# Kernel optimization log

Hardware: AMD Instinct MI355X
Metric: run time of the kernel (lower is better)

## Reference

```python
"""One inference step of a hybrid decoder trunk (Hymba-style parallel head groups: S5 diagonal SSM group + short gated convolution group) with macaron half-step SwiGLU FFNs, for two request groups sharing one set of weights.

Inputs:
  x_prompt      (BATCH, SEQ, D_MODEL)          new sequences, positions 0..SEQ-1
  x_sample      (DEC_BATCH, DEC_SEQ, D_MODEL)  new tokens at positions PAST_LEN..PAST_LEN+DEC_SEQ-1
  state_ssm_re  (DEPTH, DEC_BATCH, N_SSM_GROUPS, SSM_STATE)  real part of carried S5 state
  state_ssm_im  (DEPTH, DEC_BATCH, N_SSM_GROUPS, SSM_STATE)  imaginary part of carried S5 state
  state_conv    (DEPTH, DEC_BATCH, CONV_K-1, CONV_WIDTH)     last CONV_K-1 conv input rows
  followed by the per-layer weights (leading DEPTH axis) and final_norm (D_MODEL,).

Output tuple:
  (y_prompt (BATCH, SEQ, D_MODEL),
   y_sample (DEC_BATCH, DEC_SEQ, D_MODEL),
   new_ssm_re_prompt (DEPTH, BATCH, N_SSM_GROUPS, SSM_STATE),
   new_ssm_im_prompt (DEPTH, BATCH, N_SSM_GROUPS, SSM_STATE),
   new_conv_prompt   (DEPTH, BATCH, CONV_K-1, CONV_WIDTH),
   new_ssm_re_sample (DEPTH, DEC_BATCH, N_SSM_GROUPS, SSM_STATE),
   new_ssm_im_sample (DEPTH, DEC_BATCH, N_SSM_GROUPS, SSM_STATE),
   new_conv_sample   (DEPTH, DEC_BATCH, CONV_K-1, CONV_WIDTH))
"""
import math
import jax, jax.numpy as jnp
from jax import lax

D_MODEL = 1024
BATCH = 8
SEQ = 2048
DEPTH = 1
DEC_BATCH = 128
DEC_SEQ = 1

MIX_WIDTH = D_MODEL
SSM_WIDTH = MIX_WIDTH // 2
CONV_WIDTH = MIX_WIDTH - SSM_WIDTH
SSM_GROUP = 16
N_SSM_GROUPS = SSM_WIDTH // SSM_GROUP
SSM_STATE = 64
CONV_K = 3
D_FF = 2816
IN_PROJ_WIDTH = SSM_WIDTH + 3 * CONV_WIDTH
EPS = 1e-6
DT_MIN = 1e-3
DT_MAX = 1e-1


def rmsnorm(x, g):
    xf = x.astype(jnp.float32)
    r = lax.rsqrt(jnp.mean(xf * xf, axis=-1, keepdims=True) + EPS)
    return (xf * r * g.astype(jnp.float32)).astype(x.dtype)


def swiglu(x, w_gate, w_up, w_down):
    return (jax.nn.silu(x @ w_gate) * (x @ w_up)) @ w_down


def s5_discretize(lam_re, lam_im, log_dt, b_re, b_im):
    f32 = jnp.float32
    dt = jnp.exp(log_dt.astype(f32))[:, None]
    lr = lam_re.astype(f32)
    li = lam_im.astype(f32)
    mag = jnp.exp(lr * dt)
    ab_re = mag * jnp.cos(li * dt)
    ab_im = mag * jnp.sin(li * dt)
    den = lr * lr + li * li
    nr = ab_re - 1.0
    ni = ab_im
    coef_re = ((nr * lr + ni * li) / den)[..., None]
    coef_im = ((ni * lr - nr * li) / den)[..., None]
    br = b_re.astype(f32)
    bi = b_im.astype(f32)
    bb_re = coef_re * br - coef_im * bi
    bb_im = coef_re * bi + coef_im * br
    return ab_re, ab_im, bb_re, bb_im


def _complex_affine_combine(e1, e2):
    a1r, a1i, b1r, b1i = e1
    a2r, a2i, b2r, b2i = e2
    return (a1r * a2r - a1i * a2i,
            a1r * a2i + a1i * a2r,
            a2r * b1r - a2i * b1i + b2r,
            a2r * b1i + a2i * b1r + b2i)


def s5_mixer(u, h0_re, h0_im, lam_re, lam_im, log_dt, b_re, b_im, c_re, c_im, d_skip, w_glu, b_glu):
    f32 = jnp.float32
    bsz, seq_len, _ = u.shape
    uf = u.astype(f32)
    ug = uf.reshape(bsz, seq_len, N_SSM_GROUPS, SSM_GROUP)
    ab_re, ab_im, bb_re, bb_im = s5_discretize(lam_re, lam_im, log_dt, b_re, b_im)
    bu_re = jnp.einsum('blgc,gpc->blgp', ug, bb_re)
    bu_im = jnp.einsum('blgc,gpc->blgp', ug, bb_im)
    h0r = h0_re.astype(f32)
    h0i = h0_im.astype(f32)
    bu_re = bu_re.at[:, 0].add(ab_re * h0r - ab_im * h0i)
    bu_im = bu_im.at[:, 0].add(ab_re * h0i + ab_im * h0r)
    a_re = jnp.broadcast_to(ab_re, bu_re.shape)
    a_im = jnp.broadcast_to(ab_im, bu_im.shape)
    _, _, x_re, x_im = lax.associative_scan(_complex_affine_combine, (a_re, a_im, bu_re, bu_im), axis=1)
    y = (jnp.einsum('blgp,gcp->blgc', x_re, c_re.astype(f32))
         - jnp.einsum('blgp,gcp->blgc', x_im, c_im.astype(f32)))
    y = y.reshape(bsz, seq_len, SSM_WIDTH) + d_skip.astype(f32) * uf
    z = jax.nn.gelu(y)
    out = z * jax.nn.sigmoid(z @ w_glu.astype(f32) + b_glu.astype(f32))
    return out.astype(u.dtype), x_re[:, -1], x_im[:, -1]


def short_conv_mixer(x_in, gate_b, gate_c, buf, conv_w):
    seq_len = x_in.shape[1]
    v = gate_c * x_in
    vp = jnp.concatenate([buf.astype(v.dtype), v], axis=1)
    z = conv_w[0] * vp[:, 0:seq_len]
    for k in range(1, CONV_K):
        z = z + conv_w[k] * vp[:, k:k + seq_len]
    return gate_b * z, vp[:, -(CONV_K - 1):]


def decoder_layer(x, h_re, h_im, conv_buf,
                  ffn1_norm, ffn1_w_gate, ffn1_w_up, ffn1_w_down,
                  mix_norm, w_in,
                  ssm_lambda_re, ssm_lambda_im, ssm_log_dt, ssm_b_re, ssm_b_im,
                  ssm_c_re, ssm_c_im, ssm_d, ssm_w_glu, ssm_b_glu,
                  conv_w, w_out,
                  ffn2_norm, ffn2_w_gate, ffn2_w_up, ffn2_w_down):
    h = x + 0.5 * swiglu(rmsnorm(x, ffn1_norm), ffn1_w_gate, ffn1_w_up, ffn1_w_down)
    p = rmsnorm(h, mix_norm) @ w_in
    u = p[..., :SSM_WIDTH]
    x_conv = p[..., SSM_WIDTH:SSM_WIDTH + CONV_WIDTH]
    gate_b = p[..., SSM_WIDTH + CONV_WIDTH:SSM_WIDTH + 2 * CONV_WIDTH]
    gate_c = p[..., SSM_WIDTH + 2 * CONV_WIDTH:]
    s_out, new_re, new_im = s5_mixer(u, h_re, h_im, ssm_lambda_re, ssm_lambda_im, ssm_log_dt,
                                     ssm_b_re, ssm_b_im, ssm_c_re, ssm_c_im, ssm_d, ssm_w_glu, ssm_b_glu)
    c_out, new_buf = short_conv_mixer(x_conv, gate_b, gate_c, conv_buf, conv_w)
    h = h + jnp.concatenate([s_out, c_out.astype(s_out.dtype)], axis=-1) @ w_out
    h = h + 0.5 * swiglu(rmsnorm(h, ffn2_norm), ffn2_w_gate, ffn2_w_up, ffn2_w_down)
    return h, new_re, new_im, new_buf


def setup_inputs(seed: int = 0) -> dict:
    key = jax.random.key(seed)
    ks = jax.random.split(key, 40)
    f32 = jnp.float32

    def nrm(k, shape, scale):
        return scale * jax.random.normal(k, shape, f32)

    n_idx = jnp.arange(SSM_STATE, dtype=f32)
    gp = (DEPTH, N_SSM_GROUPS, SSM_STATE)
    return {
        "x_prompt": nrm(ks[0], (BATCH, SEQ, D_MODEL), 1.0),
        "x_sample": nrm(ks[1], (DEC_BATCH, DEC_SEQ, D_MODEL), 1.0),
        "state_ssm_re": nrm(ks[2], (DEPTH, DEC_BATCH, N_SSM_GROUPS, SSM_STATE), 0.1),
        "state_ssm_im": nrm(ks[3], (DEPTH, DEC_BATCH, N_SSM_GROUPS, SSM_STATE), 0.1),
        "state_conv": nrm(ks[4], (DEPTH, DEC_BATCH, CONV_K - 1, CONV_WIDTH), 1.0),
        "ffn1_norm": 1.0 + nrm(ks[5], (DEPTH, D_MODEL), 0.02),
        "ffn1_w_gate": nrm(ks[6], (DEPTH, D_MODEL, D_FF), D_MODEL ** -0.5),
        "ffn1_w_up": nrm(ks[7], (DEPTH, D_MODEL, D_FF), D_MODEL ** -0.5),
        "ffn1_w_down": nrm(ks[8], (DEPTH, D_FF, D_MODEL), D_FF ** -0.5),
        "mix_norm": 1.0 + nrm(ks[9], (DEPTH, D_MODEL), 0.02),
        "w_in": nrm(ks[10], (DEPTH, D_MODEL, IN_PROJ_WIDTH), D_MODEL ** -0.5),
        "ssm_lambda_re": -0.5 + nrm(ks[11], gp, 0.01),
        "ssm_lambda_im": math.pi * n_idx + nrm(ks[12], gp, 0.01),
        "ssm_log_dt": jax.random.uniform(ks[13], (DEPTH, N_SSM_GROUPS), f32,
                                         minval=math.log(DT_MIN), maxval=math.log(DT_MAX)),
        "ssm_b_re": nrm(ks[14], (DEPTH, N_SSM_GROUPS, SSM_STATE, SSM_GROUP), (2 * SSM_GROUP) ** -0.5),
        "ssm_b_im": nrm(ks[15], (DEPTH, N_SSM_GROUPS, SSM_STATE, SSM_GROUP), (2 * SSM_GROUP) ** -0.5),
        "ssm_c_re": nrm(ks[16], (DEPTH, N_SSM_GROUPS, SSM_GROUP, SSM_STATE), SSM_STATE ** -0.5),
        "ssm_c_im": nrm(ks[17], (DEPTH, N_SSM_GROUPS, SSM_GROUP, SSM_STATE), SSM_STATE ** -0.5),
        "ssm_d": nrm(ks[18], (DEPTH, SSM_WIDTH), 1.0),
        "ssm_w_glu": nrm(ks[19], (DEPTH, SSM_WIDTH, SSM_WIDTH), SSM_WIDTH ** -0.5),
        "ssm_b_glu": nrm(ks[20], (DEPTH, SSM_WIDTH), 0.02),
        "conv_w": nrm(ks[21], (DEPTH, CONV_K, CONV_WIDTH), CONV_K ** -0.5),
        "w_out": nrm(ks[22], (DEPTH, MIX_WIDTH, D_MODEL), MIX_WIDTH ** -0.5),
        "ffn2_norm": 1.0 + nrm(ks[23], (DEPTH, D_MODEL), 0.02),
        "ffn2_w_gate": nrm(ks[24], (DEPTH, D_MODEL, D_FF), D_MODEL ** -0.5),
        "ffn2_w_up": nrm(ks[25], (DEPTH, D_MODEL, D_FF), D_MODEL ** -0.5),
        "ffn2_w_down": nrm(ks[26], (DEPTH, D_FF, D_MODEL), D_FF ** -0.5),
        "final_norm": 1.0 + nrm(ks[27], (D_MODEL,), 0.02),
    }


def reference(x_prompt, x_sample, state_ssm_re, state_ssm_im, state_conv,
              ffn1_norm, ffn1_w_gate, ffn1_w_up, ffn1_w_down,
              mix_norm, w_in,
              ssm_lambda_re, ssm_lambda_im, ssm_log_dt, ssm_b_re, ssm_b_im,
              ssm_c_re, ssm_c_im, ssm_d, ssm_w_glu, ssm_b_glu,
              conv_w, w_out,
              ffn2_norm, ffn2_w_gate, ffn2_w_up, ffn2_w_down,
              final_norm):
    n_prompt = x_prompt.shape[0]
    hp = x_prompt
    hs = x_sample
    p_re, p_im, p_conv, s_re, s_im, s_conv = [], [], [], [], [], []
    for l in range(DEPTH):
        lw = (ffn1_norm[l], ffn1_w_gate[l], ffn1_w_up[l], ffn1_w_down[l],
              mix_norm[l], w_in[l],
              ssm_lambda_re[l], ssm_lambda_im[l], ssm_log_dt[l], ssm_b_re[l], ssm_b_im[l],
              ssm_c_re[l], ssm_c_im[l], ssm_d[l], ssm_w_glu[l], ssm_b_glu[l],
              conv_w[l], w_out[l],
              ffn2_norm[l], ffn2_w_gate[l], ffn2_w_up[l], ffn2_w_down[l])
        zero_h = jnp.zeros((n_prompt, N_SSM_GROUPS, SSM_STATE), jnp.float32)
        zero_buf = jnp.zeros((n_prompt, CONV_K - 1, CONV_WIDTH), x_prompt.dtype)
        hp, r_p, i_p, b_p = decoder_layer(hp, zero_h, zero_h, zero_buf, *lw)
        hs, r_s, i_s, b_s = decoder_layer(hs, state_ssm_re[l], state_ssm_im[l], state_conv[l], *lw)
        p_re.append(r_p); p_im.append(i_p); p_conv.append(b_p)
        s_re.append(r_s); s_im.append(i_s); s_conv.append(b_s)
    y_prompt = rmsnorm(hp, final_norm)
    y_sample = rmsnorm(hs, final_norm)
    new_ssm_re_prompt = jnp.stack(p_re, axis=0)
    new_ssm_im_prompt = jnp.stack(p_im, axis=0)
    new_conv_prompt = jnp.stack(p_conv, axis=0)
    new_ssm_re_sample = jnp.stack(s_re, axis=0)
    new_ssm_im_sample = jnp.stack(s_im, axis=0)
    new_conv_sample = jnp.stack(s_conv, axis=0)
    return (y_prompt, y_sample, new_ssm_re_prompt, new_ssm_im_prompt, new_conv_prompt,
            new_ssm_re_sample, new_ssm_im_sample, new_conv_sample)
```

## Files before the change

### kernel.hip

```cpp
#include <hip/hip_runtime.h>
#include <hip/hip_cooperative_groups.h>
#include <cstdio>
#include <cstdint>
namespace cg = cooperative_groups;

#define LAS __attribute__((address_space(3)))
typedef unsigned short bf16_t;
typedef short bf16x8 __attribute__((ext_vector_type(8)));
typedef float f32x4 __attribute__((ext_vector_type(4)));
typedef float f32x16 __attribute__((ext_vector_type(16)));
typedef unsigned u32x4 __attribute__((ext_vector_type(4)));
typedef unsigned u32x2 __attribute__((ext_vector_type(2)));

constexpr int DM = 1024, NPROMPT = 16384, NSAMP = 128, MROWS = NPROMPT + NSAMP, MP = 16640, DFF = 2816, SEQ = 2048, NBATCH = 8;
constexpr int NG = 32, NS = 64, PW = 2048, SSMW = 512;
constexpr int TCH = 128, NCH = SEQ / TCH;
constexpr float EPS = 1e-6f;
constexpr int NWAVES = 8, NTHREADS = 512;
constexpr int LDS_BYTES = 147456;

constexpr size_t O_REP = (size_t)MROWS * DM, O_IMP = O_REP + 16384, O_CVP = O_IMP + 16384, O_RES = O_CVP + 8192, O_IMS = O_RES + 262144, O_CVS = O_IMS + 262144;

constexpr size_t MiB = 1u << 20;
constexpr size_t WS_SS = 0;
constexpr size_t WS_TAB = 1 * MiB;
constexpr size_t T_AB = 0, T_AB16 = 16384, T_AB128 = 32768, T_BF = 49152, T_CF = T_BF + 131072;
constexpr size_t WS_WGU1 = 4 * MiB, WS_WD1 = WS_WGU1 + 11 * MiB, WS_WIN = WS_WD1 + 5632 * 1024, WS_WGLU = WS_WIN + 4 * MiB, WS_WOUT = WS_WGLU + 512 * 1024,
                 WS_WGU2 = WS_WOUT + 2 * MiB, WS_WD2 = WS_WGU2 + 11 * MiB;
constexpr size_t WS_AB = 44 * MiB;
constexpr size_t WS_ACT = 77 * MiB;
constexpr size_t WS_P = WS_ACT, WS_Z = WS_ACT + 65 * MiB;
constexpr size_t WS_MIX = 167 * MiB;
constexpr size_t WS_E = 200 * MiB;
constexpr size_t WS_PART = 202 * MiB;
constexpr size_t WS_BAR = 768 * 1024;
constexpr size_t WS_CNT = 512 * 1024;
constexpr size_t WS_END = 214 * MiB;

struct Params { const float* in[28]; float* out; unsigned char* ws; };

__device__ __forceinline__ unsigned f2bf(float f) { unsigned u = __builtin_bit_cast(unsigned, f); return (u + 0x7fffu + ((u >> 16) & 1u)) >> 16; }
__device__ __forceinline__ unsigned cvt_pk_bf16(float lo, float hi) { unsigned r; asm("v_cvt_pk_bf16_f32 %0, %1, %2" : "=v"(r) : "v"(lo), "v"(hi)); return r; }
__device__ __forceinline__ unsigned pk2(float lo, float hi) { return cvt_pk_bf16(lo, hi); }
__device__ __forceinline__ float bf2f(unsigned short b) { return __builtin_bit_cast(float, (unsigned)b << 16); }
__device__ __forceinline__ float bflo(unsigned w) { return __builtin_bit_cast(float, w << 16); }
__device__ __forceinline__ float bfhi(unsigned w) { return __builtin_bit_cast(float, w & 0xffff0000u); }
__device__ __forceinline__ float sigmoidf_(float x) { return __builtin_amdgcn_rcpf(1.0f + __builtin_amdgcn_exp2f(-1.4426950408889634f * x)); }
__device__ __forceinline__ float gelu_tanh(float y) { const float v = 0.7978845608028654f * (y + 0.044715f * y * y * y); return y * __builtin_amdgcn_rcpf(1.0f + __builtin_amdgcn_exp2f(-2.8853900817779268f * v)); }
__device__ __forceinline__ float wave_sum(float v) {
#pragma unroll
    for (int o = 1; o < 64; o <<= 1) v += __shfl_xor(v, o);
    return v;
}
#define LDS_WAIT() asm volatile("s_waitcnt lgkmcnt(0)" ::: "memory")

namespace pg8 {
constexpr int BM = 256, BK = 64, HALF = 128, HTB = HALF * BK * 2, STAGE_BYTES = 8 * HTB, NXCD = 8, WGM = 8;
__host__ __device__ __forceinline__ int lds_byte(int r, int c) { const int st = (r >> 4) * 2 + (c >> 5), rr = r & 15, cc = c & 31, ob = rr * 64 + cc * 2; return st * 1024 + (ob ^ (((ob >> 9) & 1) << 5)); }
__host__ __device__ __forceinline__ void stage_rc(int b, int& R, int& C) { const int st = b / 1024, sb = b % 1024, swz = sb ^ (((sb >> 9) & 1) << 5); R = (st >> 1) * 16 + swz / 64; C = (st & 1) * 32 + (swz % 64) / 2; }
__host__ __device__ __forceinline__ int perm32(int rho) { const int n = rho >> 4, i = rho & 15; return 8 * (i >> 2) + 4 * n + (i & 3); }
struct Unit { int pm, pn, k0, nt, split; };
struct Gemm { const bf16_t* A; const bf16_t* Bt; int M, N, K; };
struct SplitOrder {
    int nN, nwgp, nks, ntk, ntf, G, c, which;
    __device__ void init(int N, int K, int nks_, int G_, int c_, int which_ = 0) { nN = N / BM; nwgp = 64 * nN; nks = nks_; ntf = K / BK; ntk = ntf / nks_; G = G_; c = c_; which = which_; }
    __device__ bool next(int i, Unit& u) const {
        int L = i * G + c;
        if (which == 2) { if (L >= nN) return false; u.pm = 64; u.pn = L; u.k0 = 0; u.nt = ntf; u.split = -1; return true; }
        const int nsp = nks > 1 ? nN * nks : 0;
        if (L < nsp) { const int ks = L / nN; u.pm = 64; u.pn = L % nN; u.k0 = ks * ntk; u.nt = ntk; u.split = ks; return true; }
        L -= nsp;
        if (L < nwgp) {
            const int q = nwgp / NXCD, xcd = L % NXCD, off = L / NXCD; const int wgid = xcd * q + off;
            const int nig = WGM * nN, gid = wgid / nig, fm = gid * WGM;
            u.pm = fm + ((wgid % nig) % WGM); u.pn = (wgid % nig) / WGM; u.k0 = 0; u.nt = ntf; u.split = -1; return true;
        }
        if (nks > 1 || which == 1) return false;
        const int j = L - nwgp; if (j >= nN) return false;
        u.pm = 64; u.pn = j; u.k0 = 0; u.nt = ntf; u.split = -1; return true;
    }
};
struct SplitCtx { float* part; unsigned* cnt; int nks; };
template <class Epi, class Sched, bool ALIGN_EPI, bool SP2>
__device__ __forceinline__ void gemm_phase(LAS unsigned char* lds, const Gemm g, const Sched& S, const Epi& E, const SplitCtx sc) {
    int tid_ = threadIdx.x; asm volatile("" : "+v"(tid_));
    const int tid = tid_, wid = __builtin_amdgcn_readfirstlane(tid >> 6), lane = tid & 63, wr = wid >> 2, wc = wid & 3, fr = lane & 15, fq = lane >> 4;
    const int K = g.K;
    unsigned voffA[2], voffB[2];
#pragma unroll
    for (int i = 0; i < 2; ++i) { int R, C; stage_rc(tid * 16 + i * 8192, R, C); const int Rb = Epi::PERM ? ((R & ~31) + perm32(R & 31)) : R;
        voffA[i] = (unsigned)(R * K + C) * 2u; voffB[i] = (unsigned)(Rb * K + C) * 2u; }
    const size_t kstep = (size_t)(BK * 2);
    const size_t hstep = (size_t)HALF * K * 2;
    const size_t tstep = 2 * hstep;
    const unsigned ldsw = (unsigned)wid * 1024u;
    const int aoff = lds_byte(wr * 64 + fr, fq * 8), boff = lds_byte(wc * 32 + fr, fq * 8);
#define PG8_SA(b, h) (((b) * 2 + (h)) * HTB)
#define PG8_SB(b, h) ((4 + (b) * 2 + (h)) * HTB)
#define PG8_STAGE(bufoff, gbase, voff) do { _Pragma("unroll") for (int _i = 0; _i < 2; ++_i) \
        __builtin_amdgcn_global_load_lds((const unsigned*)((const char*)(gbase) + (voff)[_i]), (LAS unsigned*)(lds + (bufoff) + ldsw + _i * 8192), 16, 0, 0); } while (0)
#define PG8_LDA(dst, b, h) do { _Pragma("unroll") for (int m = 0; m < 4; ++m) _Pragma("unroll") for (int k = 0; k < 2; ++k) dst[m][k] = *(const LAS bf16x8*)(lds + PG8_SA(b, h) + aoff + m * 2048 + k * 1024); } while (0)
#define PG8_LDB(dst, b, h) do { _Pragma("unroll") for (int n = 0; n < 2; ++n) _Pragma("unroll") for (int k = 0; k < 2; ++k) dst[n][k] = *(const LAS bf16x8*)(lds + PG8_SB(b, h) + boff + n * 2048 + k * 1024); } while (0)
#define PG8_MMA(ai, bj, At, Bt) do { __builtin_amdgcn_s_setprio(1); _Pragma("unroll") for (int m = 0; m < 4; ++m) _Pragma("unroll") for (int n = 0; n < 2; ++n) _Pragma("unroll") for (int k = 0; k < 2; ++k) \
        acc[ai][bj][m][n] = __builtin_amdgcn_mfma_f32_16x16x32_bf16(Bt[n][k], At[m][k], acc[ai][bj][m][n], 0, 0, 0); __builtin_amdgcn_s_setprio(0); } while (0)
#define PG8_WAIT_V(n) asm volatile("s_waitcnt vmcnt(" #n ")" ::: "memory")
#define PG8_WAIT_L(n) asm volatile("s_waitcnt lgkmcnt(" #n ")" ::: "memory")
#define PG8_BAR __builtin_amdgcn_s_barrier()
#define PG8_SCHED __builtin_amdgcn_sched_barrier(0)
    Unit cur, nxt; int ui = 0;
    if (!S.next(0, cur)) return;
    f32x4 acc[2][2][4][2];
#pragma unroll
    for (int a = 0; a < 2; ++a)
#pragma unroll
        for (int b = 0; b < 2; ++b)
#pragma unroll
            for (int m = 0; m < 4; ++m)
#pragma unroll
                for (int n = 0; n < 2; ++n) acc[a][b][m][n] = (f32x4){0.f, 0.f, 0.f, 0.f};
    bf16x8 At[4][2], B0[2][2], B1[2][2];
    const char* cA = (const char*)g.A + (size_t)cur.pm * tstep + (size_t)cur.k0 * kstep; const char* cB = (const char*)g.Bt + (size_t)cur.pn * tstep + (size_t)cur.k0 * kstep;
// ... 198 lines not shown
        asm volatile("s_waitcnt vmcnt(0) lgkmcnt(0)" ::: "memory"); __builtin_amdgcn_s_barrier(); asm volatile("" ::: "memory");
        float sv[2][4]; f32x4 gnv[2][2];
#pragma unroll
        for (int ai = 0; ai < 2; ++ai)
#pragma unroll
            for (int m = 0; m < 4; ++m) sv[ai][m] = __hip_atomic_load(ssn + u.pm * 256 + ai * 128 + wr * 64 + m * 16 + fr, __ATOMIC_RELAXED, __HIP_MEMORY_SCOPE_AGENT);
#pragma unroll
        for (int bj = 0; bj < 2; ++bj)
#pragma unroll
            for (int n = 0; n < 2; ++n) gnv[bj][n] = *(const f32x4*)(gamma + u.pn * 256 + bj * 128 + wc * 32 + 8 * fq + 4 * n);
#pragma unroll
        for (int ai = 0; ai < 2; ++ai)
#pragma unroll
            for (int m = 0; m < 4; ++m) {
                const int row = u.pm * 256 + ai * 128 + wr * 64 + m * 16 + fr;
                const float rs = __builtin_amdgcn_rsqf(sv[ai][m] * (1.0f / DM) + EPS);
#pragma unroll
                for (int bj = 0; bj < 2; ++bj)
#pragma unroll
                    for (int n = 0; n < 2; ++n) {
                        const int col = u.pn * 256 + bj * 128 + wc * 32 + 8 * fq + 4 * n;
                        *(f32x4*)(out + (size_t)row * DM + col) = acc[ai][bj][m][n] * rs * gnv[bj][n];
                    }
            }
    }
};
struct EpiInProj {
    static constexpr bool PERM = true;
    bf16_t* p; const float* ss;
    __device__ __forceinline__ void operator()(const f32x4 (&acc)[2][2][4][2], const pg8::Unit& u, int wr, int wc, int fr_, int fq_) const {
        int fr = fr_, fq = fq_; asm volatile("" : "+v"(fr), "+v"(fq));
#pragma unroll
        for (int ai = 0; ai < 2; ++ai)
#pragma unroll
            for (int m = 0; m < 4; ++m) {
                const int row = u.pm * 256 + ai * 128 + wr * 64 + m * 16 + fr;
                const float rs = __builtin_amdgcn_rsqf(ss[row] * (1.0f / DM) + EPS);
                if (u.pn < 4) {
#pragma unroll
                    for (int bj = 0; bj < 2; ++bj) {
                        const f32x4 a = acc[ai][bj][m][0] * rs, b = acc[ai][bj][m][1] * rs;
                        u32x4 w; w.x = pk2(a[0], a[1]); w.y = pk2(a[2], a[3]); w.z = pk2(b[0], b[1]); w.w = pk2(b[2], b[3]);
                        *(u32x4*)(p + (size_t)row * PW + u.pn * 256 + bj * 128 + wc * 32 + 8 * fq) = w;
                    }
                } else {
                    const float r2 = rs * rs;
                    const f32x4 a = acc[ai][0][m][0] * acc[ai][1][m][0] * r2, b = acc[ai][0][m][1] * acc[ai][1][m][1] * r2;
                    u32x4 w; w.x = pk2(a[0], a[1]); w.y = pk2(a[2], a[3]); w.z = pk2(b[0], b[1]); w.w = pk2(b[2], b[3]);
                    *(u32x4*)(p + (size_t)row * PW + 1024 + (u.pn - 4) * 128 + wc * 32 + 8 * fq) = w;
                }
            }
    }
};
struct EpiGlu {
    static constexpr bool PERM = true;
    const bf16_t* z; const float* bias; bf16_t* mix;
    __device__ __forceinline__ void operator()(const f32x4 (&acc)[2][2][4][2], const pg8::Unit& u, int wr, int wc, int fr, int fq) const {
#pragma unroll
        for (int bj = 0; bj < 2; ++bj) {
            const int col = u.pn * 256 + bj * 128 + wc * 32 + 8 * fq;
            const f32x4 b0 = *(const f32x4*)(bias + col), b1 = *(const f32x4*)(bias + col + 4);
            u32x4 zv[2][4];
#pragma unroll
            for (int ai = 0; ai < 2; ++ai)
#pragma unroll
                for (int m = 0; m < 4; ++m) zv[ai][m] = *(const u32x4*)(z + (size_t)(u.pm * 256 + ai * 128 + wr * 64 + m * 16 + fr) * SSMW + col);
#pragma unroll
            for (int ai = 0; ai < 2; ++ai)
#pragma unroll
                for (int m = 0; m < 4; ++m) {
                    const int row = u.pm * 256 + ai * 128 + wr * 64 + m * 16 + fr;
                    const u32x4 zz = zv[ai][m];
                    const f32x4 a = acc[ai][bj][m][0] + b0, b = acc[ai][bj][m][1] + b1;
                    u32x4 w;
                    w.x = pk2(bflo(zz.x) * sigmoidf_(a[0]), bfhi(zz.x) * sigmoidf_(a[1]));
                    w.y = pk2(bflo(zz.y) * sigmoidf_(a[2]), bfhi(zz.y) * sigmoidf_(a[3]));
                    w.z = pk2(bflo(zz.z) * sigmoidf_(b[0]), bfhi(zz.z) * sigmoidf_(b[1]));
                    w.w = pk2(bflo(zz.w) * sigmoidf_(b[2]), bfhi(zz.w) * sigmoidf_(b[3]));
                    *(u32x4*)(mix + (size_t)row * DM + col) = w;
                }
        }
    }
};

template <bool BASE_X, bool WRITE_HB, int NKS>
__device__ __forceinline__ void sample_finalize(const float* part, unsigned* cnt, int nks, int nsplit_units, const float* xs, float* out, bf16_t* hb, float* ssn, float scale,
                                                int bid, int wave, int lane, int tid, LAS unsigned char* lds) {
    if (bid >= 128) return;
    if (tid == 0) {
        unsigned sp = 0;
        while (__hip_atomic_load(cnt, __ATOMIC_RELAXED, __HIP_MEMORY_SCOPE_AGENT) < (unsigned)nsplit_units) { __builtin_amdgcn_s_sleep(2); if (++sp > (1u << 22)) break; }
        __builtin_amdgcn_fence(__ATOMIC_ACQUIRE, "agent");
        asm volatile("s_waitcnt vmcnt(0)" ::: "memory");
    }
    __syncthreads();
    if (wave < 4) {
        const int r = bid, col = wave * 256 + lane * 4, row = NPROMPT + r;
        f32x4 pv[NKS];
#pragma unroll
        for (int ks = 0; ks < NKS; ++ks) pv[ks] = *(const f32x4*)(part + ((size_t)ks * 128 + r) * DM + col);
        f32x4 s = (f32x4){0.f, 0.f, 0.f, 0.f};
#pragma unroll
        for (int ks = 0; ks < NKS; ++ks) s += pv[ks];
        f32x4 hv; { const u32x2 hw = *(const u32x2*)(hb + (size_t)row * DM + col); hv = (f32x4){bflo(hw.x), bfhi(hw.x), bflo(hw.y), bfhi(hw.y)} + s * scale; }
        if (WRITE_HB) { u32x2 w; w.x = pk2(hv[0], hv[1]); w.y = pk2(hv[2], hv[3]); *(u32x2*)(hb + (size_t)row * DM + col) = w; }
        float sq = (hv[0] * hv[0] + hv[1] * hv[1]) + (hv[2] * hv[2] + hv[3] * hv[3]);
        sq = wave_sum(sq);
        if (lane == 0) atomicAdd(ssn + row, sq);
    }
}

template <int NKS>
__device__ __forceinline__ void sample_finalize_norm(const float* part, unsigned* cnt, int nks, int nsplit_units, float* out, const bf16_t* hb, const float* gamma, float scale,
                                                     int bid, int wave, int lane, int tid, LAS unsigned char* lds) {
    if (bid >= 128) return;
    if (tid == 0) {
        unsigned sp = 0;
        while (__hip_atomic_load(cnt, __ATOMIC_RELAXED, __HIP_MEMORY_SCOPE_AGENT) < (unsigned)nsplit_units) { __builtin_amdgcn_s_sleep(2); if (++sp > (1u << 22)) break; }
        __builtin_amdgcn_fence(__ATOMIC_ACQUIRE, "agent");
        asm volatile("s_waitcnt vmcnt(0)" ::: "memory");
    }
    __syncthreads();
    LAS float* red = (LAS float*)(lds + 131072 + 1024);
    const int r = bid, col = (wave & 3) * 256 + lane * 4, row = NPROMPT + r;
    f32x4 hv = (f32x4){0.f, 0.f, 0.f, 0.f};
    if (wave < 4) {
        f32x4 pv[NKS];
#pragma unroll
        for (int ks = 0; ks < NKS; ++ks) pv[ks] = *(const f32x4*)(part + ((size_t)ks * 128 + r) * DM + col);
        f32x4 s = (f32x4){0.f, 0.f, 0.f, 0.f};
#pragma unroll
        for (int ks = 0; ks < NKS; ++ks) s += pv[ks];
        { const u32x2 hw = *(const u32x2*)(hb + (size_t)row * DM + col); hv = (f32x4){bflo(hw.x), bfhi(hw.x), bflo(hw.y), bfhi(hw.y)} + s * scale; }
        float sq = (hv[0] * hv[0] + hv[1] * hv[1]) + (hv[2] * hv[2] + hv[3] * hv[3]);
        sq = wave_sum(sq);
        if (lane == 0) red[wave] = sq;
    }
    __syncthreads();
    if (wave < 4) {
        const float tot = (red[0] + red[1]) + (red[2] + red[3]);
        const float rs = __builtin_amdgcn_rsqf(tot * (1.0f / DM) + EPS);
        const f32x4 gn = *(const f32x4*)(gamma + col);
        *(f32x4*)(out + (size_t)row * DM + col) = hv * rs * gn;
    }
}

__device__ __forceinline__ void transpose_item(const float* W, int N, int k0, int n0, bf16_t* WT, int K, int drow0, const float* gain, LAS float* scr, int lane) {
    float wv[32];
    const float* wp = W + (size_t)(k0 + (lane >> 5)) * N + n0 + (lane & 31);
#pragma unroll
    for (int i = 0; i < 32; ++i) wv[i] = wp[(size_t)(2 * i) * N];
    const float gsc = gain ? gain[k0 + lane] : 1.0f;
#pragma unroll
    for (int i = 0; i < 32; ++i) { const int kk = 2 * i + (lane >> 5); scr[kk * 33 + (lane & 31)] = wv[i] * __shfl(gsc, kk); }
    LDS_WAIT();
    const int c = lane & 7;
#pragma unroll
    for (int j = 0; j < 4; ++j) { const int n = (lane >> 3) + 8 * j; const LAS float* s = scr + (8 * c) * 33 + n;
        u32x4 o; o.x = pk2(s[0 * 33], s[1 * 33]); o.y = pk2(s[2 * 33], s[3 * 33]); o.z = pk2(s[4 * 33], s[5 * 33]); o.w = pk2(s[6 * 33], s[7 * 33]);
        *(u32x4*)(WT + (size_t)(drow0 + n) * K + k0 + 8 * c) = o; }
    LDS_WAIT();
}
template <int GU>
__device__ __forceinline__ void transpose_matrix(const float* W, int K, int N, bf16_t* WT, const float* gain, LAS float* scr, int lane, int gw, int NGW) {
    const int nblk = N / 32, nitems = (K / 64) * nblk;
    for (int it = gw; it < nitems; it += NGW) {
        const int kb = it / nblk, nb = it % nblk, n0 = nb * 32;
        int drow0;
        if (GU == 0) drow0 = n0;
        else if (GU == 3) {
            const int seg = n0 >> 9, j = n0 & 511;
            drow0 = seg == 0 ? j : seg == 2 ? 512 + j : (4 + (j >> 7)) * 256 + (j & 127) + (seg == 3 ? 128 : 0);
        } else drow0 = 256 * (n0 / 128) + (n0 % 128) + (GU == 2 ? 128 : 0);
        transpose_item(W, N, kb * 64, n0, WT, K, drow0, gain, scr, lane);
    }
}

__device__ __forceinline__ int tau32(int r) { return (r & 3) + 4 * (r >> 3) + 16 * ((r >> 2) & 1); }
constexpr int XS_STRIDE = 272, XS_BYTES = 32 * XS_STRIDE;

template <int MODE>
__device__ __forceinline__ void ssm_item(const Params& P, LAS unsigned char* xs, int lane, int item) {
    unsigned char* ws = P.ws;
    const bf16_t* pb = (const bf16_t*)(ws + WS_P);
    bf16_t* zb = (bf16_t*)(ws + WS_Z);
    const float2* tab_ab = (const float2*)(ws + WS_TAB + T_AB);
    const float2* tab_ab16 = (const float2*)(ws + WS_TAB + T_AB16);
    const float2* tab_ab128 = (const float2*)(ws + WS_TAB + T_AB128);
    float2* Eb = (float2*)(ws + WS_E);
    const int c = lane & 31, h = lane >> 5;
    int g, b = 0, ch = 0, row0, nblk;
    if (MODE == 2) { g = item & 31; const int sb = item >> 5; row0 = NPROMPT + sb * 32; nblk = 1; b = sb * 32; }
    else { g = item & 31; ch = (item >> 5) % NCH; b = item / (32 * NCH); row0 = b * SEQ + ch * TCH; nblk = TCH / 32; }
    const float2 a0 = tab_ab[g * 64 + c], a1 = tab_ab[g * 64 + c + 32];
    bf16x8 bfr[4];
#pragma unroll
// ... 232 lines not shown
        Eb[((size_t)(bh * NCH + ch) * 32 + g) * 64 + c] = make_float2(x0r, x0i); Eb[((size_t)(bh * NCH + ch) * 32 + g) * 64 + c + 32] = make_float2(x1r, x1i);
    }
    if (MODE == 1) {
        if (ch == NCH - 1) {
            float* ore = P.out + O_REP; float* oim = P.out + O_IMP; const size_t o = ((size_t)bh * 32 + g) * 64 + c;
            ore[o] = x0r; oim[o] = x0i; ore[o + 32] = x1r; oim[o + 32] = x1i;
        }
    }
}

__device__ __forceinline__ void conv_items(const Params& P, int it0, int it1, int stride) {
    unsigned char* ws = P.ws;
    const bf16_t* pbuf = (const bf16_t*)(ws + WS_P);
    bf16_t* mix = (bf16_t*)(ws + WS_MIX);
    const float* cw = P.in[21]; const float* scv = P.in[4];
        for (int it = it0; it < it1; it += stride) {
            const int row = it >> 6, c8 = (it & 63) * 8;
            const bf16_t* pr = pbuf + (size_t)row * PW;
            const u32x4 vc = *(const u32x4*)(pr + 1024 + c8), gb = *(const u32x4*)(pr + 512 + c8);
            float v0[8], v1[8], v2[8], gbf[8];
#pragma unroll
            for (int q = 0; q < 4; ++q) { v0[2 * q] = bflo(vc[q]); v0[2 * q + 1] = bfhi(vc[q]); gbf[2 * q] = bflo(gb[q]); gbf[2 * q + 1] = bfhi(gb[q]); }
            if (row < NPROMPT) {
                const int t = row & (SEQ - 1);
                if (t >= 1) { const u32x4 x1 = *(const u32x4*)(pr - PW + 1024 + c8);
#pragma unroll
                    for (int q = 0; q < 4; ++q) { v1[2 * q] = bflo(x1[q]); v1[2 * q + 1] = bfhi(x1[q]); } }
                else {
#pragma unroll
                    for (int q = 0; q < 8; ++q) v1[q] = 0.f; }
                if (t >= 2) { const u32x4 x2 = *(const u32x4*)(pr - 2 * PW + 1024 + c8);
#pragma unroll
                    for (int q = 0; q < 4; ++q) { v2[2 * q] = bflo(x2[q]); v2[2 * q + 1] = bfhi(x2[q]); } }
                else {
#pragma unroll
                    for (int q = 0; q < 8; ++q) v2[q] = 0.f; }
                if (t == SEQ - 1) { float* o = P.out + O_CVP + (size_t)(row >> 11) * 1024 + c8;
#pragma unroll
                    for (int q = 0; q < 8; ++q) { o[q] = v1[q]; o[512 + q] = v0[q]; } }
            } else {
                const int sb = row - NPROMPT; const float* bf = scv + (size_t)sb * 1024 + c8;
#pragma unroll
                for (int q = 0; q < 8; ++q) { v2[q] = bf[q]; v1[q] = bf[512 + q]; }
                float* o = P.out + O_CVS + (size_t)sb * 1024 + c8;
#pragma unroll
                for (int q = 0; q < 8; ++q) { o[q] = v1[q]; o[512 + q] = v0[q]; }
            }
            float co[8];
#pragma unroll
            for (int q = 0; q < 8; ++q) co[q] = gbf[q] * (cw[c8 + q] * v2[q] + cw[512 + c8 + q] * v1[q] + cw[1024 + c8 + q] * v0[q]);
            u32x4 w; w.x = pk2(co[0], co[1]); w.y = pk2(co[2], co[3]); w.z = pk2(co[4], co[5]); w.w = pk2(co[6], co[7]);
            *(u32x4*)(mix + (size_t)row * DM + 512 + c8) = w;
        }
}

typedef __attribute__((address_space(1))) unsigned gu32;
#define XB_TMO      128
#define XB_XCNT(j)  (256  + 64 * (j))
#define XB_XSUB(j)  (1280 + 64 * (j))
#define XB_XGEN(j)  (2304 + 64 * (j))
#define XB_TOP      3328
#define XB_TOPGEN   3392
#define XCD_BAR_WORDS 3456
#define XB_SPIN_CAP (1u << 18)

__device__ __forceinline__ unsigned xb_ld(unsigned* p)              { return __hip_atomic_load(p, __ATOMIC_RELAXED, __HIP_MEMORY_SCOPE_AGENT); }
__device__ __forceinline__ unsigned xb_add(unsigned* p, unsigned v) { return __hip_atomic_fetch_add(p, v, __ATOMIC_RELAXED, __HIP_MEMORY_SCOPE_AGENT); }
__device__ __forceinline__ unsigned xb_xcc_id() { return (unsigned)__builtin_amdgcn_s_getreg((3 << 11) | 20) & 0xFu; }
#define XB_SPIN(cond, bar) do { unsigned _sp = 0; while (cond) { __builtin_amdgcn_s_sleep(1); \
    if ((++_sp & 255u) == 0u) { if (xb_ld(&(bar)[XB_TMO])) break; if (_sp > XB_SPIN_CAP) { atomicAdd(&(bar)[XB_TMO], 1u); break; } } } } while (0)

struct XcdBarrier {
    unsigned* bar; unsigned x;
    volatile LAS unsigned* st;
};

__device__ __forceinline__ XcdBarrier xcd_barrier_post(unsigned* bar, volatile LAS unsigned* st) {
    XcdBarrier b; b.bar = bar; b.x = xb_xcc_id(); b.st = st;
    if (threadIdx.x == 0) (void)xb_add(&bar[XB_XCNT(b.x)], 1u);
    return b;
}
__device__ __forceinline__ void xcd_barrier_complete(unsigned* bar, unsigned x, unsigned& nloc, unsigned& nx) {
    const unsigned G = gridDim.x * gridDim.y * gridDim.z;
    unsigned sum, cnt, mine, sp = 0u;
    for (;;) {
        sum = 0u; cnt = 0u; mine = 0u;
#pragma unroll
        for (unsigned j = 0; j < 16; ++j) { const unsigned c = xb_ld(&bar[XB_XCNT(j)]); sum += c; cnt += (c > 0u) ? 1u : 0u; mine = (j == x) ? c : mine; }
        if (sum == G) break;
        __builtin_amdgcn_s_sleep(1);
        if ((++sp & 255u) == 0u) { if (xb_ld(&bar[XB_TMO])) break; if (sp > XB_SPIN_CAP) { atomicAdd(&bar[XB_TMO], 1u); break; } }
    }
    nloc = mine > 0u ? mine : 1u; nx = cnt > 0u ? cnt : 1u;
}

__device__ __forceinline__ void xcd_barrier(const XcdBarrier& b) {
    asm volatile("s_waitcnt vmcnt(0)" ::: "memory");
    __syncthreads();
    if (threadIdx.x == 0) {
        unsigned* bar = b.bar;
        __builtin_amdgcn_s_waitcnt(0);
        unsigned nloc = b.st[0], nx = b.st[1];
        if (nloc == 0u) { xcd_barrier_complete(bar, b.x, nloc, nx); b.st[0] = nloc; b.st[1] = nx; }
        const unsigned old = xb_add(&bar[XB_XSUB(b.x)], 1u);
        const unsigned gen = old / nloc;
        if (old + 1u == (gen + 1u) * nloc) {
// ... 83 lines not shown
                {
                    const int st = (nt & 1) * 32 + (ln & 31), part = nt >> 1, chn = 8 * (ln >> 5) + j;
                    const int gi = g * 64 + st;
                    const float dt = expf(ldt[g]); const float lr = lre[gi], li = lim[gi];
                    const float mag = expf(lr * dt); const float th = li * dt;
                    const float ar = mag * cosf(th), ai = mag * sinf(th);
                    const float den = lr * lr + li * li, nr = ar - 1.0f, ni = ai;
                    const float cr = (nr * lr + ni * li) / den, ci = (ni * lr - nr * li) / den;
                    const float br = bre[(size_t)gi * 16 + chn], bi = bim[(size_t)gi * 16 + chn];
                    const float v = part == 0 ? (cr * br - ci * bi) : (cr * bi + ci * br);
                    t_bf[i] = (bf16_t)f2bf(v);
                }
                {
                    const int kk = nt, k = kk * 32 + 8 * (ln >> 4) + j, chn = ln & 15, cc = k >> 2, sel = k & 3;
                    const int st = cc + ((sel >> 1) ? 32 : 0);
                    const size_t ci_ = ((size_t)g * 16 + chn) * 64 + st;
                    const float v = (sel & 1) ? -cim[ci_] : cre[ci_];
                    t_cf[i] = (bf16_t)f2bf(v);
                }
            }
        }
    }
    if (gridDim.y == 7) grid.sync();
    xcd_barrier(xbar);

    {
        pg8::Gemm g{ab, (const bf16_t*)(ws + WS_WGU1), MP, 2 * DFF, DM}; pg8::SplitOrder S; S.init(2 * DFF, DM, 1, G, bid);
        EpiGateUp E{act, ss};
        pg8::gemm_phase<EpiGateUp, pg8::SplitOrder, true, true>(lds, g, S, E, pg8::SplitCtx{nullptr, nullptr, 1});
        const int first_idle = (65 * 22) % G;
        if (bid >= first_idle) {
            LAS float* scr = (LAS float*)(lds + wave * 16384);
            const int w2 = (bid - first_idle) * NWAVES + wave, NW2 = (G - first_idle) * NWAVES;
            transpose_matrix<0>(P.in[8], DFF, DM, (bf16_t*)(ws + WS_WD1), nullptr, scr, lane, w2, NW2);
            transpose_matrix<3>(P.in[10], DM, PW, (bf16_t*)(ws + WS_WIN), P.in[9], scr, lane, w2, NW2);
            transpose_matrix<0>(P.in[19], SSMW, SSMW, (bf16_t*)(ws + WS_WGLU), nullptr, scr, lane, w2, NW2);
            transpose_matrix<0>(P.in[22], DM, DM, (bf16_t*)(ws + WS_WOUT), nullptr, scr, lane, w2, NW2);
        }
    }
    xcd_barrier(xbar);
    {
        pg8::Gemm g{act, (const bf16_t*)(ws + WS_WD1), MP, DM, DFF}; pg8::SplitOrder S; S.init(DM, DFF, 22, G, bid);
        EpiResid<false> E{xp, xsamp, ab, ss + MP, 0.5f};
        pg8::gemm_phase<EpiResid<false>, pg8::SplitOrder, true, true>(lds, g, S, E, pg8::SplitCtx{(float*)(ws + WS_PART), (unsigned*)(ws + WS_CNT), 22});
        sample_finalize<true, true, 22>((const float*)(ws + WS_PART), (unsigned*)(ws + WS_CNT), 22, 88, xsamp, P.out, ab, ss + MP, 0.5f, bid, wave, lane, tid, lds);
    }
    xcd_barrier(xbar);
    {
        pg8::Gemm g{ab, (const bf16_t*)(ws + WS_WIN), MP, PW, DM}; pg8::SplitOrder S; S.init(PW, DM, 1, G, bid, 1);
        EpiInProj E{pbuf, ss + MP};
        pg8::gemm_phase<EpiInProj, pg8::SplitOrder, true, true>(lds, g, S, E, pg8::SplitCtx{nullptr, nullptr, 1});
    }
    xcd_barrier(xbar);
    if (bid < 8) {
        pg8::Gemm g{ab, (const bf16_t*)(ws + WS_WIN), MP, PW, DM}; pg8::SplitOrder S; S.init(PW, DM, 1, G, bid, 2);
        EpiInProj E{pbuf, ss + MP};
        pg8::gemm_phase<EpiInProj, pg8::SplitOrder, true, true>(lds, g, S, E, pg8::SplitCtx{nullptr, nullptr, 1});
    } else {
        LAS unsigned char* xs = lds + wave * XS_BYTES;
        const int gw4 = (bid - 8) * NWAVES + wave, NGW4 = (G - 8) * NWAVES;
        for (int it = gw4; it < NBATCH * NCH * 32; it += NGW4) { if (((it >> 5) % NCH) != NCH - 1) ssm_item<0>(P, xs, lane, it); }
        conv_items(P, (bid - 8) * NTHREADS + tid, NPROMPT * 64, (G - 8) * NTHREADS);
    }
    xcd_barrier(xbar);
    {
        LAS unsigned char* xs = lds + wave * XS_BYTES;
        for (int it = gw; it < (NBATCH / 2) * NCH * 32 + (NSAMP / 32) * 32; it += NGW) {
            if (it < (NBATCH / 2) * NCH * 32) ssm_pair_item<1>(P, xs, lane, it); else ssm_item<2>(P, xs, lane, it - (NBATCH / 2) * NCH * 32);
        }
        conv_items(P, NPROMPT * 64 + bid * NTHREADS + tid, MROWS * 64, G * NTHREADS);
    }
    xcd_barrier(xbar);
    {
        pg8::Gemm g{zbuf, (const bf16_t*)(ws + WS_WGLU), MP, SSMW, SSMW}; pg8::SplitOrder S; S.init(SSMW, SSMW, 1, G, bid);
        EpiGlu E{zbuf, P.in[20], mix};
        pg8::gemm_phase<EpiGlu, pg8::SplitOrder, true, true>(lds, g, S, E, pg8::SplitCtx{nullptr, nullptr, 1});
        const int first_idle = (65 * 2) % G;
        if (bid >= first_idle) {
            LAS float* scr = (LAS float*)(lds + wave * 16384);
            const int w2 = (bid - first_idle) * NWAVES + wave, NW2 = (G - first_idle) * NWAVES;
            transpose_matrix<1>(P.in[24], DM, DFF, (bf16_t*)(ws + WS_WGU2), P.in[23], scr, lane, w2, NW2);
            transpose_matrix<2>(P.in[25], DM, DFF, (bf16_t*)(ws + WS_WGU2), P.in[23], scr, lane, w2, NW2);
        }
    }
    xcd_barrier(xbar);
    {
        pg8::Gemm g{mix, (const bf16_t*)(ws + WS_WOUT), MP, DM, DM}; pg8::SplitOrder S; S.init(DM, DM, 8, G, bid);
        EpiResid<false> E{xp, xsamp, ab, ss + 2 * MP, 1.0f};
        pg8::gemm_phase<EpiResid<false>, pg8::SplitOrder, true, true>(lds, g, S, E, pg8::SplitCtx{(float*)(ws + WS_PART), (unsigned*)(ws + WS_CNT) + 160, 8});
        sample_finalize<true, true, 8>((const float*)(ws + WS_PART), (unsigned*)(ws + WS_CNT) + 160, 8, 32, xsamp, P.out, ab, ss + 2 * MP, 1.0f, bid, wave, lane, tid, lds);
    }
    xcd_barrier(xbar);
    {
        pg8::Gemm g{ab, (const bf16_t*)(ws + WS_WGU2), MP, 2 * DFF, DM}; pg8::SplitOrder S; S.init(2 * DFF, DM, 1, G, bid);
        EpiGateUp E{act, ss + 2 * MP};
        pg8::gemm_phase<EpiGateUp, pg8::SplitOrder, true, true>(lds, g, S, E, pg8::SplitCtx{nullptr, nullptr, 1});
        const int first_idle = (65 * 22) % G;
        if (bid >= first_idle) {
            LAS float* scr = (LAS float*)(lds + wave * 16384);
            const int w2 = (bid - first_idle) * NWAVES + wave, NW2 = (G - first_idle) * NWAVES;
            transpose_matrix<0>(P.in[26], DFF, DM, (bf16_t*)(ws + WS_WD2), nullptr, scr, lane, w2, NW2);
        }
    }
    xcd_barrier(xbar);
    {
        pg8::Gemm g{act, (const bf16_t*)(ws + WS_WD2), MP, DM, DFF}; pg8::SplitOrder S; S.init(DM, DFF, 22, G, bid);
        EpiFinal E{P.out, ab, ss + 3 * MP, (unsigned*)(ws + WS_CNT) + 64, P.in[27], 0.5f};
        pg8::gemm_phase<EpiFinal, pg8::SplitOrder, true, true>(lds, g, S, E, pg8::SplitCtx{(float*)(ws + WS_PART), (unsigned*)(ws + WS_CNT) + 32, 22});
        sample_finalize_norm<22>((const float*)(ws + WS_PART), (unsigned*)(ws + WS_CNT) + 32, 22, 88, P.out, ab, P.in[27], 0.5f, bid, wave, lane, tid, lds);
    }
}

extern "C" void kernel_launch(void* const* d_in, const int* in_sizes, int n_in, void* d_out, int out_size, void* d_ws, size_t ws_size, hipStream_t stream) {
    static int grid_blocks = 0;
    if (grid_blocks == 0) {
// ... 20 lines not shown
```

Baseline: 769.0 us.

## Split-K the sample-row in-projection across 32 blocks and process prompt conv in row quads

The 128 sample rows of the in-projection GEMM, previously run by 8 blocks over the full K, are now split four ways in K across 32 blocks. Each block writes fp32 partials and a counter-gated finalize sums them and applies the norm scale and gating. The prompt convolution is rewritten to handle four consecutive rows per thread, reusing the overlapping input rows and weights and writing the carried conv state at sequence end. This shortens the critical path of the sample slice but leaves fewer blocks for the concurrent prompt SSM/conv work, and adds partial-buffer traffic plus a spin-wait.

```diff
diff --git a/kernel.hip b/kernel.hip
--- a/kernel.hip
+++ b/kernel.hip
@@ -66,7 +66,7 @@
     __device__ void init(int N, int K, int nks_, int G_, int c_, int which_ = 0) { nN = N / BM; nwgp = 64 * nN; nks = nks_; ntf = K / BK; ntk = ntf / nks_; G = G_; c = c_; which = which_; }
     __device__ bool next(int i, Unit& u) const {
         int L = i * G + c;
-        if (which == 2) { if (L >= nN) return false; u.pm = 64; u.pn = L; u.k0 = 0; u.nt = ntf; u.split = -1; return true; }
+        if (which == 2) { if (L >= nN * nks) return false; const int ks = L / nN; u.pm = 64; u.pn = L % nN; u.k0 = ks * ntk; u.nt = ntk; u.split = nks > 1 ? ks : -1; return true; }
         const int nsp = nks > 1 ? nN * nks : 0;
         if (L < nsp) { const int ks = L / nN; u.pm = 64; u.pn = L % nN; u.k0 = ks * ntk; u.nt = ntk; u.split = ks; return true; }
         L -= nsp;
@@ -371,6 +371,10 @@
             }
     }
 };
+struct EpiPartOnly {
+    static constexpr bool PERM = true;
+    __device__ __forceinline__ void operator()(const f32x4 (&)[2][2][4][2], const pg8::Unit&, int, int, int, int) const {}
+};
 struct EpiGlu {
     static constexpr bool PERM = true;
     const bf16_t* z; const float* bias; bf16_t* mix;
@@ -461,6 +465,56 @@
         const float rs = __builtin_amdgcn_rsqf(tot * (1.0f / DM) + EPS);
         const f32x4 gn = *(const f32x4*)(gamma + col);
         *(f32x4*)(out + (size_t)row * DM + col) = hv * rs * gn;
+    }
+}
+
+template <int NKS>
+__device__ __forceinline__ void sample_finalize_inproj(const float* part, unsigned* cnt, int nsplit_units, const float* ss, bf16_t* p, int bid, int wave, int lane, int tid) {
+    if (tid == 0) {
+        unsigned sp = 0;
+        while (__hip_atomic_load(cnt, __ATOMIC_RELAXED, __HIP_MEMORY_SCOPE_AGENT) < (unsigned)nsplit_units) { __builtin_amdgcn_s_sleep(2); if (++sp > (1u << 22)) break; }
+        __builtin_amdgcn_fence(__ATOMIC_ACQUIRE, "agent");
+        asm volatile("s_waitcnt vmcnt(0)" ::: "memory");
+    }
+    __syncthreads();
+    const int r = bid * 4 + (wave >> 1), row = NPROMPT + r;
+    const float rs = __builtin_amdgcn_rsqf(ss[row] * (1.0f / DM) + EPS);
+    if ((wave & 1) == 0) {
+        const int col = lane * 16;
+        f32x4 pv[NKS][4];
+#pragma unroll
+        for (int ks = 0; ks < NKS; ++ks)
+#pragma unroll
+            for (int j = 0; j < 4; ++j) pv[ks][j] = *(const f32x4*)(part + ((size_t)ks * 128 + r) * PW + col + 4 * j);
+        u32x4 w[2];
+#pragma unroll
+        for (int j = 0; j < 4; ++j) {
+            f32x4 s = pv[0][j];
+#pragma unroll
+            for (int ks = 1; ks < NKS; ++ks) s += pv[ks][j];
+            s = s * rs;
+            w[j >> 1][(j & 1) * 2] = pk2(s[0], s[1]); w[j >> 1][(j & 1) * 2 + 1] = pk2(s[2], s[3]);
+        }
+        *(u32x4*)(p + (size_t)row * PW + col) = w[0];
+        *(u32x4*)(p + (size_t)row * PW + col + 8) = w[1];
+    } else {
+        const int chn = lane * 8, xcol = 1024 + (chn >> 7) * 256 + (chn & 127);
+        f32x4 px[NKS][2], pg[NKS][2];
+#pragma unroll
+        for (int ks = 0; ks < NKS; ++ks)
+#pragma unroll
+            for (int j = 0; j < 2; ++j) { px[ks][j] = *(const f32x4*)(part + ((size_t)ks * 128 + r) * PW + xcol + 4 * j); pg[ks][j] = *(const f32x4*)(part + ((size_t)ks * 128 + r) * PW + xcol + 128 + 4 * j); }
+        const float r2 = rs * rs;
+        u32x4 w;
+#pragma unroll
+        for (int j = 0; j < 2; ++j) {
+            f32x4 sx = px[0][j], sg = pg[0][j];
+#pragma unroll
+            for (int ks = 1; ks < NKS; ++ks) { sx += px[ks][j]; sg += pg[ks][j]; }
+            const f32x4 v = sx * sg * r2;
+            w[2 * j] = pk2(v[0], v[1]); w[2 * j + 1] = pk2(v[2], v[3]);
+        }
+        *(u32x4*)(p + (size_t)row * PW + 1024 + chn) = w;
     }
 }
 
@@ -799,6 +853,50 @@
             u32x4 w; w.x = pk2(co[0], co[1]); w.y = pk2(co[2], co[3]); w.z = pk2(co[4], co[5]); w.w = pk2(co[6], co[7]);
             *(u32x4*)(mix + (size_t)row * DM + 512 + c8) = w;
         }
+}
+
+__device__ __forceinline__ void conv_prompt_quads(const Params& P, int q0, int q1, int stride) {
+    unsigned char* ws = P.ws;
+    const bf16_t* pbuf = (const bf16_t*)(ws + WS_P);
+    bf16_t* mix = (bf16_t*)(ws + WS_MIX);
+    const float* cw = P.in[21];
+    for (int qi = q0; qi < q1; qi += stride) {
+        const int row = (qi >> 6) * 4, c8 = (qi & 63) * 8, t0 = row & (SEQ - 1);
+        const bf16_t* pr = pbuf + (size_t)row * PW;
+        const bf16_t* prm = t0 ? pr : pr + 2 * PW;
+        u32x4 vv[6], gb[4];
+        vv[0] = *(const u32x4*)(prm - 2 * PW + 1024 + c8); vv[1] = *(const u32x4*)(prm - PW + 1024 + c8);
+#pragma unroll
+        for (int r = 0; r < 4; ++r) { vv[2 + r] = *(const u32x4*)(pr + (size_t)r * PW + 1024 + c8); gb[r] = *(const u32x4*)(pr + (size_t)r * PW + 512 + c8); }
+        float w0[8], w1[8], w2[8];
+#pragma unroll
+        for (int q = 0; q < 8; ++q) { w0[q] = cw[c8 + q]; w1[q] = cw[512 + c8 + q]; w2[q] = cw[1024 + c8 + q]; }
+        float vf[6][8];
+#pragma unroll
+        for (int r = 0; r < 6; ++r)
+#pragma unroll
+            for (int q = 0; q < 4; ++q) { vf[r][2 * q] = bflo(vv[r][q]); vf[r][2 * q + 1] = bfhi(vv[r][q]); }
+        if (t0 == 0) {
+#pragma unroll
+            for (int q = 0; q < 8; ++q) { vf[0][q] = 0.f; vf[1][q] = 0.f; }
+        }
+#pragma unroll
+        for (int r = 0; r < 4; ++r) {
+            float co[8];
+#pragma unroll
+            for (int q = 0; q < 4; ++q) {
+                co[2 * q] = bflo(gb[r][q]) * (w0[2 * q] * vf[r][2 * q] + w1[2 * q] * vf[r + 1][2 * q] + w2[2 * q] * vf[r + 2][2 * q]);
+                co[2 * q + 1] = bfhi(gb[r][q]) * (w0[2 * q + 1] * vf[r][2 * q + 1] + w1[2 * q + 1] * vf[r + 1][2 * q + 1] + w2[2 * q + 1] * vf[r + 2][2 * q + 1]);
+            }
+            u32x4 w; w.x = pk2(co[0], co[1]); w.y = pk2(co[2], co[3]); w.z = pk2(co[4], co[5]); w.w = pk2(co[6], co[7]);
+            *(u32x4*)(mix + (size_t)(row + r) * DM + 512 + c8) = w;
+        }
+        if (t0 == SEQ - 4) {
+            float* o = P.out + O_CVP + (size_t)(row >> 11) * 1024 + c8;
+#pragma unroll
+            for (int q = 0; q < 8; ++q) { o[q] = vf[4][q]; o[512 + q] = vf[5][q]; }
+        }
+    }
 }
 
 typedef __attribute__((address_space(1))) unsigned gu32;
@@ -988,15 +1086,16 @@
         pg8::gemm_phase<EpiInProj, pg8::SplitOrder, true, true>(lds, g, S, E, pg8::SplitCtx{nullptr, nullptr, 1});
     }
     xcd_barrier(xbar);
-    if (bid < 8) {
-        pg8::Gemm g{ab, (const bf16_t*)(ws + WS_WIN), MP, PW, DM}; pg8::SplitOrder S; S.init(PW, DM, 1, G, bid, 2);
-        EpiInProj E{pbuf, ss + MP};
-        pg8::gemm_phase<EpiInProj, pg8::SplitOrder, true, true>(lds, g, S, E, pg8::SplitCtx{nullptr, nullptr, 1});
+    if (bid < 32) {
+        pg8::Gemm g{ab, (const bf16_t*)(ws + WS_WIN), MP, PW, DM}; pg8::SplitOrder S; S.init(PW, DM, 4, G, bid, 2);
+        EpiPartOnly E{};
+        pg8::gemm_phase<EpiPartOnly, pg8::SplitOrder, true, true>(lds, g, S, E, pg8::SplitCtx{(float*)(ws + WS_PART), (unsigned*)(ws + WS_CNT) + 192, 4});
+        sample_finalize_inproj<4>((const float*)(ws + WS_PART), (unsigned*)(ws + WS_CNT) + 192, 32, ss + MP, pbuf, bid, wave, lane, tid);
     } else {
         LAS unsigned char* xs = lds + wave * XS_BYTES;
-        const int gw4 = (bid - 8) * NWAVES + wave, NGW4 = (G - 8) * NWAVES;
+        const int gw4 = (bid - 32) * NWAVES + wave, NGW4 = (G - 32) * NWAVES;
         for (int it = gw4; it < NBATCH * NCH * 32; it += NGW4) { if (((it >> 5) % NCH) != NCH - 1) ssm_item<0>(P, xs, lane, it); }
-        conv_items(P, (bid - 8) * NTHREADS + tid, NPROMPT * 64, (G - 8) * NTHREADS);
+        conv_prompt_quads(P, (bid - 32) * NTHREADS + tid, (NPROMPT / 4) * 64, (G - 32) * NTHREADS);
     }
     xcd_barrier(xbar);
     {
```

New measurement: 764.4 us (median of 2 runs). No clear change (-0.6%).
